# Optimization experiments

Hardware: AMD Instinct MI355X
Metric: run time of the kernel (lower is better)

The kernel has to match this reference:

```python
"""One layer of a hybrid autoregressive decoder trunk with Hymba-style parallel head groups.

Inputs (see setup_inputs): x (BATCH, SEQ, D_MODEL) float32 plus all learned parameters.
Output: (BATCH, SEQ, D_MODEL).

Per layer: h = h + W_out [GLA heads | sliding-window GQA heads](RMSNorm(h) W_in);
           h = h + W_2 relu(RMSNorm(h) W_1)^2.
16 learned meta tokens are prepended before the first layer and dropped after the final RMSNorm.
"""
import jax, jax.numpy as jnp
from jax import lax
import numpy as np

D_MODEL = 1024
BATCH = 2
SEQ = 8192
DEPTH = 1

N_META = 16
D_MIX = D_MODEL
GLA_HEADS = 4
GLA_DK = D_MIX // 4 // GLA_HEADS
GLA_DV = D_MIX // 2 // GLA_HEADS
GLA_RANK = 16
GLA_TAU = 16.0
GLA_CHUNK = 64
GLA_PAD = GLA_CHUNK - N_META
SWA_HEADS = 8
SWA_KV_HEADS = 2
SWA_GROUP = SWA_HEADS // SWA_KV_HEADS
SWA_HD = D_MIX // 2 // SWA_HEADS
SWA_WINDOW = 128
SWA_BLOCK = 128
ROPE_DIM = SWA_HD // 4
ROPE_THETA = 500000.0
D_FF = 4 * D_MODEL
EPS = 1e-5

IN_SIZES = (GLA_HEADS * GLA_DK,
            GLA_HEADS * GLA_DK,
            GLA_HEADS * GLA_DV,
            GLA_HEADS * GLA_DV,
            GLA_RANK,
            SWA_HEADS * SWA_HD,
            SWA_KV_HEADS * SWA_HD,
            SWA_KV_HEADS * SWA_HD)
D_IN = sum(IN_SIZES)


def rmsnorm(x, w):
    xf = x.astype(jnp.float32)
    y = xf * lax.rsqrt(jnp.mean(jnp.square(xf), axis=-1, keepdims=True) + EPS)
    return (y * w.astype(jnp.float32)).astype(x.dtype)


def partial_rope(x, pos):
    inv_freq = 1.0 / (ROPE_THETA ** (jnp.arange(0, ROPE_DIM, 2, dtype=jnp.float32) / ROPE_DIM))
    ang = pos.astype(jnp.float32)[:, None] * inv_freq[None, :]
    ang = jnp.concatenate([ang, ang], axis=-1)[:, None, :]
    cos, sin = jnp.cos(ang), jnp.sin(ang)
    xr = x[..., :ROPE_DIM].astype(jnp.float32)
    half = ROPE_DIM // 2
    rot = jnp.concatenate([-xr[..., half:], xr[..., :half]], axis=-1)
    xr = (xr * cos + rot * sin).astype(x.dtype)
    return jnp.concatenate([xr, x[..., ROPE_DIM:]], axis=-1)


def gla_chunk_step(S, inp):
    q, k, v, g = inp
    b = jnp.cumsum(g, axis=2)
    causal = jnp.tril(jnp.ones((GLA_CHUNK, GLA_CHUNK), dtype=bool))
    diff = b[:, :, :, None, :] - b[:, :, None, :, :]
    decay = jnp.exp(jnp.where(causal[None, None, :, :, None], diff, -jnp.inf))
    A = jnp.einsum('bhid,bhjd,bhijd->bhij', q, k, decay)
    o = (jnp.einsum('bhij,bhjv->bhiv', A, v)
         + jnp.einsum('bhid,bhdv->bhiv', q * jnp.exp(b), S))
    b_last = b[:, :, -1:, :]
    S = (jnp.exp(b_last[:, :, 0, :])[..., None] * S
         + jnp.einsum('bhjd,bhjv->bhdv', k * jnp.exp(b_last - b), v))
    return S, o


def gla_mixer(q, k, v, r, lr, w_gate_up, b_gate, gla_norm_w):
    B, L, _ = q.shape
    dtype = q.dtype
    g = jax.nn.log_sigmoid((lr @ w_gate_up + b_gate).astype(jnp.float32)) / GLA_TAU
    q = q.astype(jnp.float32).reshape(B, L, GLA_HEADS, GLA_DK) * (GLA_DK ** -0.5)
    k = k.astype(jnp.float32).reshape(B, L, GLA_HEADS, GLA_DK)
    v = v.astype(jnp.float32).reshape(B, L, GLA_HEADS, GLA_DV)
    g = g.reshape(B, L, GLA_HEADS, GLA_DK)
    pad = ((0, 0), (GLA_PAD, 0), (0, 0), (0, 0))
    Lp = L + GLA_PAD
    n_chunks = Lp // GLA_CHUNK

    def to_chunks(t):
        t = jnp.pad(t, pad).reshape(B, n_chunks, GLA_CHUNK, GLA_HEADS, t.shape[-1])
        return t.transpose(1, 0, 3, 2, 4)

    S0 = jnp.zeros((B, GLA_HEADS, GLA_DK, GLA_DV), jnp.float32)
    _, o = lax.scan(gla_chunk_step, S0, (to_chunks(q), to_chunks(k), to_chunks(v), to_chunks(g)))
    o = o.transpose(1, 0, 3, 2, 4).reshape(B, Lp, GLA_HEADS, GLA_DV)[:, GLA_PAD:]
    o = rmsnorm(o.astype(dtype), gla_norm_w)
    o = o * jax.nn.silu(r.reshape(B, L, GLA_HEADS, GLA_DV))
    return o.reshape(B, L, GLA_HEADS * GLA_DV)


def sink_softmax(scores, sink):
    sink_b = jnp.broadcast_to(sink, scores.shape[:-1] + (1,))
    p = jax.nn.softmax(jnp.concatenate([scores, sink_b], axis=-1), axis=-1)
    return p[..., :-1]


def swa_mixer(q, k, v, sinks, pos):
    B, L, _ = q.shape
    dtype = q.dtype
    q = partial_rope(q.reshape(B, L, SWA_HEADS, SWA_HD), pos) * (SWA_HD ** -0.5)
    k = partial_rope(k.reshape(B, L, SWA_KV_HEADS, SWA_HD), pos)
    v = v.reshape(B, L, SWA_KV_HEADS, SWA_HD)
    q = q.reshape(B, L, SWA_KV_HEADS, SWA_GROUP, SWA_HD)
    qm, qr = q[:, :N_META], q[:, N_META:]
    km, kr = k[:, :N_META], k[:, N_META:]
    vm, vr = v[:, :N_META], v[:, N_META:]
    sink = sinks.astype(jnp.float32).reshape(SWA_KV_HEADS, SWA_GROUP)

    sm = jnp.einsum('bqkgd,bjkd->bkgqj', qm, km).astype(jnp.float32)
    mmask = jnp.tril(jnp.ones((N_META, N_META), dtype=bool))
    pm = sink_softmax(jnp.where(mmask, sm, -jnp.inf), sink[None, :, :, None, None])
    om = jnp.einsum('bkgqj,bjkd->bqkgd', pm.astype(dtype), vm).reshape(B, N_META, SWA_HEADS * SWA_HD)

    S = L - N_META
    nb = S // SWA_BLOCK
    qb = qr.reshape(B, nb, SWA_BLOCK, SWA_KV_HEADS, SWA_GROUP, SWA_HD)

    def band(t):
        cur = t.reshape(B, nb, SWA_BLOCK, SWA_KV_HEADS, SWA_HD)
        prev = jnp.pad(t, ((0, 0), (SWA_BLOCK, 0), (0, 0), (0, 0)))[:, :S]
        prev = prev.reshape(B, nb, SWA_BLOCK, SWA_KV_HEADS, SWA_HD)
        return jnp.concatenate([prev, cur], axis=2)

    kw, vw = band(kr), band(vr)
    s_meta = jnp.einsum('bnqkgd,bjkd->bnkgqj', qb, km).astype(jnp.float32)
    s_win = jnp.einsum('bnqkgd,bnjkd->bnkgqj', qb, kw).astype(jnp.float32)
    rr = jnp.arange(SWA_BLOCK)[:, None]
    jj = jnp.arange(2 * SWA_BLOCK)[None, :]
    dist = SWA_BLOCK + rr - jj
    in_band = (dist >= 0) & (dist < SWA_WINDOW)
    blk = jnp.arange(nb)[:, None, None]
    wmask = in_band[None] & ((blk > 0) | (jj[None] >= SWA_BLOCK))
    s_win = jnp.where(wmask[None, :, None, None], s_win, -jnp.inf)
    p = sink_softmax(jnp.concatenate([s_meta, s_win], axis=-1),
                     sink[None, None, :, :, None, None]).astype(dtype)
    orr = (jnp.einsum('bnkgqj,bjkd->bnqkgd', p[..., :N_META], vm)
           + jnp.einsum('bnkgqj,bnjkd->bnqkgd', p[..., N_META:], vw))
    orr = orr.reshape(B, S, SWA_HEADS * SWA_HD)
    return jnp.concatenate([om, orr], axis=1)


def hybrid_layer(h, pos, norm_mix_w, w_in, w_gate_up, b_gate, gla_norm_w, sinks,
                 w_out, norm_ff_w, w_ff1, w_ff2):
    u = rmsnorm(h, norm_mix_w)
    proj = u @ w_in
    split_points = np.cumsum(IN_SIZES)[:-1].tolist()
    gq, gk, gv, gr, glr, sq, sk, sv = jnp.split(proj, split_points, axis=-1)
    o_gla = gla_mixer(gq, gk, gv, gr, glr, w_gate_up, b_gate, gla_norm_w)
    o_swa = swa_mixer(sq, sk, sv, sinks, pos)
    h = h + jnp.concatenate([o_gla, o_swa], axis=-1) @ w_out
    f = rmsnorm(h, norm_ff_w)
    return h + jnp.square(jax.nn.relu(f @ w_ff1)) @ w_ff2


def setup_inputs(seed: int = 0) -> dict:
    key = jax.random.key(seed)
    ks = jax.random.split(key, 14)
    f32 = jnp.float32
    nrm = lambda k, shape, s: jax.random.normal(k, shape, f32) * s
    return {
        "x": nrm(ks[0], (BATCH, SEQ, D_MODEL), 1.0),
        "meta_tokens": nrm(ks[1], (N_META, D_MODEL), 1.0),
        "norm_mix_w": 1.0 + nrm(ks[2], (DEPTH, D_MODEL), 0.02),
        "w_in": nrm(ks[3], (DEPTH, D_MODEL, D_IN), D_MODEL ** -0.5),
        "w_gate_up": nrm(ks[4], (DEPTH, GLA_RANK, GLA_HEADS * GLA_DK), GLA_RANK ** -0.5),
        "b_gate": nrm(ks[5], (DEPTH, GLA_HEADS * GLA_DK), 0.1),
        "gla_norm_w": 1.0 + nrm(ks[6], (DEPTH, GLA_DV), 0.02),
        "sinks": nrm(ks[7], (DEPTH, SWA_HEADS), 1.0),
        "w_out": nrm(ks[8], (DEPTH, D_MIX, D_MODEL), D_MIX ** -0.5),
        "norm_ff_w": 1.0 + nrm(ks[9], (DEPTH, D_MODEL), 0.02),
        "w_ff1": nrm(ks[10], (DEPTH, D_MODEL, D_FF), D_MODEL ** -0.5),
        "w_ff2": nrm(ks[11], (DEPTH, D_FF, D_MODEL), D_FF ** -0.5),
        "final_norm_w": 1.0 + nrm(ks[12], (D_MODEL,), 0.02),
    }


def reference(x, meta_tokens, norm_mix_w, w_in, w_gate_up, b_gate, gla_norm_w, sinks,
              w_out, norm_ff_w, w_ff1, w_ff2, final_norm_w):
    B = x.shape[0]
    meta = jnp.broadcast_to(meta_tokens[None].astype(x.dtype), (B, N_META, D_MODEL))
    h = jnp.concatenate([meta, x], axis=1)
    pos = jnp.arange(h.shape[1], dtype=jnp.int32)
    for layer in range(DEPTH):
        h = hybrid_layer(h, pos, norm_mix_w[layer], w_in[layer], w_gate_up[layer], b_gate[layer],
                         gla_norm_w[layer], sinks[layer], w_out[layer], norm_ff_w[layer],
                         w_ff1[layer], w_ff2[layer])
    return rmsnorm(h, final_norm_w)[:, N_META:]
```

## Files before the change

kernel.hip:

```cpp
#include <hip/hip_runtime.h>
#include <hip/hip_cooperative_groups.h>
#include <cstdio>
#include <cstdint>
namespace cg = cooperative_groups;
namespace pg8 {
#define PG8_LAS __attribute__((address_space(3)))
typedef unsigned short bf16_t;
typedef short bf16x8 __attribute__((ext_vector_type(8)));
typedef float f32x4 __attribute__((ext_vector_type(4)));
typedef unsigned u32x4 __attribute__((ext_vector_type(4)));
constexpr int BM = 256, BK = 64, HALF = 128, HTB = HALF * BK * 2  , STAGE_BYTES = 8 * HTB, NXCD = 8, WGM = 8;

__host__ __device__ __forceinline__ int lds_byte(int r, int c) { const int st = (r >> 4) * 2 + (c >> 5), rr = r & 15, cc = c & 31, ob = rr * 64 + cc * 2; return st * 1024 + (ob ^ (((ob >> 9) & 1) << 5)); }
__host__ __device__ __forceinline__ void stage_rc(int b, int& R, int& C) { const int st = b / 1024, sb = b % 1024, swz = sb ^ (((sb >> 9) & 1) << 5); R = (st >> 1) * 16 + swz / 64; C = (st & 1) * 32 + (swz % 64) / 2; }
__host__ __device__ __forceinline__ int perm32(int rho) { const int n = rho >> 4, i = rho & 15; return 8 * (i >> 2) + 4 * n + (i & 3); }

struct Unit { int pm, pn; };
struct Gemm { const bf16_t* A; const bf16_t* Bt; int M, N, K; };

struct StaticOrder {
    int nM, nN, nwg, G, c;
    __host__ __device__ void init(int M, int N, int G_, int c_) { nM = M / BM; nN = N / BM; nwg = nM * nN; G = G_; c = c_; }
    __host__ __device__ bool next(int i, Unit& u) const {
        const long L = (long)i * G + c; if (L >= nwg) return false;
// ... 97 lines not shown
            }
        }
        if constexpr (ALIGN_EPI) { if (wr == 0) PG8_BAR; }
        if constexpr (!Epi::AFTER_DRAIN) { E(acc, cur, wr, wc, fr, fq); S.done(cur); }
        if (!has_next) break;
#pragma unroll
        for (int a = 0; a < 2; ++a)
#pragma unroll
            for (int b = 0; b < 2; ++b)
#pragma unroll
                for (int m = 0; m < 4; ++m)
#pragma unroll
                    for (int n = 0; n < 2; ++n) acc[a][b][m][n] = (f32x4){0.f, 0.f, 0.f, 0.f};
        cur = nxt; cA = nA; cB = nB; ++ui;
        if constexpr (ALIGN_EPI) { if (wr == 1) PG8_BAR; }
    }
    PG8_WAIT_V(0);
    if constexpr (!ALIGN_EPI) { if (wr == 0) PG8_BAR; }
    PG8_BAR;
    if constexpr (Epi::AFTER_DRAIN) { E.fused(acc, cur, wr, wc, fr, fq, lds, wid, lane); S.done(cur); }
#undef PG8_SA
#undef PG8_SB
#undef PG8_STAGE
#undef PG8_LDA
#undef PG8_LDB
#undef PG8_MMA
#undef PG8_WAIT_V
#undef PG8_WAIT_L
#undef PG8_BAR
#undef PG8_SCHED
}
}

#ifndef MK_MULTI
#define MK_MULTI 0
#endif
constexpr int T = 8192, NBATCH = 2, M = NBATCH * T, D = 1024, FF = 4096, DIN = 2320, NIN = 2560, LDP = 2304, NMETA = 16, PMW = 1040;
constexpr int GQ = 0, GK = 256, GV = 512, GR = 1024, SQ = 1536, SK = 2048, SV = 2176;
constexpr float EPS = 1e-5f, LOG2E = 1.4426950408889634f;
constexpr size_t MiB = 1u << 20;
constexpr size_t WS_SSQ2 = 0, WS_SSQ3 = 65536, WS_PM = 131072, WS_ROPE = 262144;
constexpr size_t WS_WIN = 1 * MiB, WS_WO = 6 * MiB, WS_W1 = 8 * MiB, WS_W2 = 16 * MiB, WS_DC = 24 * MiB;
constexpr size_t WS_XN = 26 * MiB, WS_PROJ = 58 * MiB, WS_G = 130 * MiB, WS_DST = 146 * MiB, WS_ACT = 58 * MiB, WS_ST = 186 * MiB, WS_MIX = 202 * MiB, WS_END = 234 * MiB;
constexpr size_t WS_BAR = 25 * MiB, BAR_BYTES = 16384;
constexpr int LDS_BAR_OFF = 131072, LDS_BYTES = 131072 + 64;

typedef unsigned short bf16;
typedef short bf16x8 __attribute__((ext_vector_type(8)));
typedef float f32x4 __attribute__((ext_vector_type(4)));
typedef unsigned u32x4 __attribute__((ext_vector_type(4)));
typedef unsigned u32x2 __attribute__((ext_vector_type(2)));
using pg8::cvt_pk_bf16;

__device__ __forceinline__ float bf2f(unsigned short b) { return __uint_as_float((unsigned)b << 16); }
__device__ __forceinline__ float fexp(float x) { return __builtin_amdgcn_exp2f(x * LOG2E); }
__device__ __forceinline__ float wave_sum(float v) {
#pragma unroll
    for (int o = 1; o < 64; o <<= 1) v += __shfl_xor(v, o);
    return v;
}
__device__ __forceinline__ float logsig(float v) {
    const float e = __builtin_amdgcn_exp2f(-fabsf(v) * LOG2E);
    return fminf(v, 0.f) - __builtin_amdgcn_logf(1.f + e) * 0.6931471805599453f;
}
__device__ __forceinline__ u32x4 pack8(f32x4 a, f32x4 b) { u32x4 w; w.x = cvt_pk_bf16(a[0], a[1]); w.y = cvt_pk_bf16(a[2], a[3]); w.z = cvt_pk_bf16(b[0], b[1]); w.w = cvt_pk_bf16(b[2], b[3]); return w; }

// ... 127 lines not shown
#pragma unroll
            for (int m = 0; m < 4; ++m) { const int row = row0 + ai * HALF + m * 16; const size_t off = (size_t)row * 1024 + col0; float ss = 0.f;
#pragma unroll
                for (int bj = 0; bj < 2; ++bj) { const f32x4 x0 = *(const f32x4*)(base + off + bj * HALF), x1 = *(const f32x4*)(base + off + bj * HALF + 4);
                    const f32x4 h0 = acc[ai][bj][m][0] + x0, h1 = acc[ai][bj][m][1] + x1;
                    *(f32x4*)(out + off + bj * HALF) = h0; *(f32x4*)(out + off + bj * HALF + 4) = h1;
                    if (hb) { u32x4 w; w.x = cvt_pk_bf16(h0[0], h0[1]); w.y = cvt_pk_bf16(h0[2], h0[3]); w.z = cvt_pk_bf16(h1[0], h1[1]); w.w = cvt_pk_bf16(h1[2], h1[3]); *(u32x4*)(hb + off + bj * HALF) = w; }
                    ss += (h0[0] * h0[0] + h0[1] * h0[1]) + (h0[2] * h0[2] + h0[3] * h0[3]) + (h1[0] * h1[0] + h1[1] * h1[1]) + (h1[2] * h1[2] + h1[3] * h1[3]); }
                ss += __shfl_xor(ss, 16); ss += __shfl_xor(ss, 32);
                if (fq == 0) atomicAdd(ssq + row, ss); }
    }
};
struct EpiFF1 {
    static constexpr bool PERM = true, AFTER_DRAIN = false;
    bf16_t* O; const float* ssq;
    __device__ __forceinline__ void operator()(const f32x4 (&acc)[2][2][4][2], const Unit& u, int wr, int wc, int fr, int fq) const {
        const int row0 = u.pm * BM + wr * 64 + fr, col0 = u.pn * BM + wc * 32 + 8 * fq;
#pragma unroll
        for (int ai = 0; ai < 2; ++ai)
#pragma unroll
            for (int m = 0; m < 4; ++m) { const int row = row0 + ai * HALF + m * 16; const float rs = __builtin_amdgcn_rsqf(ssq[row] * (1.f / 1024.f) + 1e-5f);
                bf16_t* rowp = O + (size_t)row * 4096 + col0;
#pragma unroll
                for (int bj = 0; bj < 2; ++bj) { f32x4 v0 = acc[ai][bj][m][0] * rs, v1 = acc[ai][bj][m][1] * rs;
#pragma unroll
                    for (int e = 0; e < 4; ++e) { const float a = fmaxf(v0[e], 0.f), b = fmaxf(v1[e], 0.f); v0[e] = a * a; v1[e] = b * b; }
                    u32x4 w; w.x = cvt_pk_bf16(v0[0], v0[1]); w.y = cvt_pk_bf16(v0[2], v0[3]); w.z = cvt_pk_bf16(v1[0], v1[1]); w.w = cvt_pk_bf16(v1[2], v1[3]);
                    *(u32x4*)(rowp + bj * HALF) = w; } }
    }
};
}

__device__ __forceinline__ void p0_transpose_item(const float* W, int ldw, int K, const float* scale, bf16* WT, int src_col0, int dst_row0, int k0, float* scr, int lane) {
#pragma unroll 8
    for (int i = 0; i < 32; ++i) { const int kk = 2 * i + (lane >> 5); float v = W[(size_t)(k0 + kk) * ldw + src_col0 + (lane & 31)]; if (scale) v *= scale[k0 + kk]; scr[kk * 33 + (lane & 31)] = v; }
    asm volatile("s_waitcnt lgkmcnt(0)" ::: "memory");
    const int c = lane & 7;
#pragma unroll
    for (int j = 0; j < 4; ++j) { const int n = (lane >> 3) + 8 * j; const float* s = scr + (8 * c) * 33 + n;
        u32x4 o; o.x = cvt_pk_bf16(s[0 * 33], s[1 * 33]); o.y = cvt_pk_bf16(s[2 * 33], s[3 * 33]); o.z = cvt_pk_bf16(s[4 * 33], s[5 * 33]); o.w = cvt_pk_bf16(s[6 * 33], s[7 * 33]);
        *(u32x4*)(WT + (size_t)(dst_row0 + n) * K + k0 + 8 * c) = o; }
    asm volatile("s_waitcnt lgkmcnt(0)" ::: "memory");
}

__device__ __forceinline__ void p0_prologue(const Args& a, unsigned char* lds) {
    const int tid = threadIdx.x, lane = tid & 63, wave = tid >> 6, G = gridDim.x, blk = blockIdx.x;
    unsigned char* ws = a.ws;
    const float* x = a.in[0]; const float* meta = a.in[1]; const float* nmw = a.in[2]; const float* w_in = a.in[3]; const float* wgu = a.in[4];
    const float* w_out = a.in[8]; const float* nfw = a.in[9]; const float* w1 = a.in[10]; const float* w2 = a.in[11];
    bf16* WIN = (bf16*)(ws + WS_WIN); bf16* WO = (bf16*)(ws + WS_WO); bf16* W1 = (bf16*)(ws + WS_W1); bf16* W2 = (bf16*)(ws + WS_W2); bf16* XN = (bf16*)(ws + WS_XN);
    const int gtid = blk * 512 + tid, NT = G * 512;
    for (int e = gtid; e < 32768; e += NT) ((float*)(ws + WS_SSQ2))[e] = 0.f;
    for (int e = gtid; e < (T + NMETA) * 8; e += NT) { const int pos = e >> 3, i = e & 7;
        const float inv = exp2f(-(float)i * (18.931568569324174f * 0.125f)); const float ang = (float)pos * inv;
        double r = (double)ang * 0.15915494309189535; r -= floor(r); const float rf = (float)r;
        float* rp = (float*)(ws + WS_ROPE) + (size_t)pos * 16; rp[i] = __builtin_amdgcn_cosf(rf); rp[8 + i] = __builtin_amdgcn_sinf(rf); }
    if (blk < 17) {
        float* um = (float*)lds; float* red = (float*)(lds + 65536);
        for (int r = 2 * wave; r < 2 * wave + 2; ++r) { const f32x4* xr = (const f32x4*)(meta + (size_t)r * D) + lane; f32x4 v[4]; float s = 0.f;
#pragma unroll
            for (int j = 0; j < 4; ++j) { v[j] = xr[64 * j]; s += (v[j][0] * v[j][0] + v[j][1] * v[j][1]) + (v[j][2] * v[j][2] + v[j][3] * v[j][3]); }
            const float rstd = 1.0f / sqrtf(wave_sum(s) * (1.f / D) + EPS);
#pragma unroll
            for (int j = 0; j < 4; ++j) { const f32x4 w = ((const f32x4*)nmw)[lane + 64 * j]; ((f32x4*)(um + r * D))[lane + 64 * j] = v[j] * rstd * w; } }
        __syncthreads();
        const int col = tid & 63, ks = tid >> 6, j = 64 * blk + col; const bool valid = j < PMW;
        const int src = j < 768 ? 256 + j : (j < 784 ? 1536 + (j - 768) : 2064 + (j - 784));
        float acc[16];
#pragma unroll
        for (int r = 0; r < 16; ++r) acc[r] = 0.f;
        if (valid) for (int k = 128 * ks; k < 128 * ks + 128; k += 4) {
            const float w0 = w_in[(size_t)k * DIN + src], w1_ = w_in[(size_t)(k + 1) * DIN + src], w2_ = w_in[(size_t)(k + 2) * DIN + src], w3 = w_in[(size_t)(k + 3) * DIN + src];
#pragma unroll
            for (int r = 0; r < 16; ++r) { const f32x4 uv = *(const f32x4*)(um + r * D + k); acc[r] += (uv[0] * w0 + uv[1] * w1_) + (uv[2] * w2_ + uv[3] * w3); } }
#pragma unroll
        for (int r = 0; r < 16; ++r) red[(ks * 16 + r) * 64 + col] = acc[r];
        __syncthreads();
        for (int o = tid; o < 1024; o += 512) { const int r = o >> 6, c = o & 63; float s = 0.f;
#pragma unroll
            for (int k2 = 0; k2 < 8; ++k2) s += red[(k2 * 16 + r) * 64 + c];
            if (64 * blk + c < PMW) ((float*)(ws + WS_PM))[r * PMW + 64 * blk + c] = s; }
        __syncthreads();
    }
    for (int e = gtid; e < 256 * 128; e += NT) { const int n = e >> 7, k8 = e & 127; float wg[16];
#pragma unroll
        for (int r = 0; r < 16; ++r) wg[r] = wgu[r * 256 + n];
        float o[8];
#pragma unroll
        for (int kk = 0; kk < 8; ++kk) { const int k = 8 * k8 + kk; const f32x4* p = (const f32x4*)(w_in + (size_t)k * DIN + 1536); float s = 0.f;
#pragma unroll
            for (int q = 0; q < 4; ++q) { const f32x4 v = p[q]; s += (v[0] * wg[4 * q] + v[1] * wg[4 * q + 1]) + (v[2] * wg[4 * q + 2] + v[3] * wg[4 * q + 3]); }
            o[kk] = s * nmw[k]; }
        u32x4 w; w.x = cvt_pk_bf16(o[0], o[1]); w.y = cvt_pk_bf16(o[2], o[3]); w.z = cvt_pk_bf16(o[4], o[5]); w.w = cvt_pk_bf16(o[6], o[7]);
        *(u32x4*)(WIN + (size_t)(2304 + n) * D + 8 * k8) = w; }
    float* scr = (float*)lds + wave * 2112;
    const int gw = blk * 8 + wave, NGW = G * 8;
    constexpr int I_IN = 16 * 72, I_O = 16 * 32, I_1 = 16 * 128, I_2 = 64 * 32, NITEMS = I_IN + I_O + I_1 + I_2;
    for (int it = gw; it < NITEMS; it += NGW) { int r = it;
        if (r < I_IN) { const int kb = r / 72, nb = r % 72, dr = 32 * nb; p0_transpose_item(w_in, DIN, D, nmw, WIN, dr < 1536 ? dr : dr + 16, dr, 64 * kb, scr, lane); continue; } r -= I_IN;
        if (r < I_O) { const int kb = r / 32, nb = r % 32; p0_transpose_item(w_out, D, D, nullptr, WO, 32 * nb, 32 * nb, 64 * kb, scr, lane); continue; } r -= I_O;
        if (r < I_1) { const int kb = r / 128, nb = r % 128; p0_transpose_item(w1, FF, D, nfw, W1, 32 * nb, 32 * nb, 64 * kb, scr, lane); continue; } r -= I_1;
        { const int kb = r / 32, nb = r % 32; p0_transpose_item(w2, D, FF, nullptr, W2, 32 * nb, 32 * nb, 64 * kb, scr, lane); } }
    for (int m = gw; m < M; m += NGW) { const f32x4* xr = (const f32x4*)(x + (size_t)m * D) + lane; f32x4 v[4]; float s = 0.f;
#pragma unroll
        for (int j = 0; j < 4; ++j) { v[j] = xr[64 * j]; s += (v[j][0] * v[j][0] + v[j][1] * v[j][1]) + (v[j][2] * v[j][2] + v[j][3] * v[j][3]); }
        const float rstd = 1.0f / sqrtf(wave_sum(s) * (1.f / D) + EPS);
        u32x2* o8 = (u32x2*)(XN + (size_t)m * D) + lane;
#pragma unroll
        for (int j = 0; j < 4; ++j) { u32x2 w; w.x = cvt_pk_bf16(v[j][0] * rstd, v[j][1] * rstd); w.y = cvt_pk_bf16(v[j][2] * rstd, v[j][3] * rstd); o8[64 * j] = w; } }
}

__device__ __forceinline__ void swa_phase(const Args& a, unsigned char* lds) {
    const int tid = threadIdx.x, lane = tid & 63, w = tid >> 6, fr = lane & 15, fq = lane >> 4;
    unsigned char* ws = a.ws;
    const bf16* P = (const bf16*)(ws + WS_PROJ); const float* PM = (const float*)(ws + WS_PM); const float* rope = (const float*)(ws + WS_ROPE);
    bf16* MIX = (bf16*)(ws + WS_MIX); const float* sinks = a.in[7];
    bf16* KS = (bf16*)lds;
    bf16* VT = (bf16*)(lds + 39168);
    for (int unit = blockIdx.x; unit < 256; unit += gridDim.x) {
        const int b = unit >> 7, n = (unit >> 1) & 63, kv = unit & 1;
        const size_t tok0 = (size_t)b * T + 128 * n;
#pragma unroll
        for (int i = 0; i < 4; ++i) { const int c = tid + 512 * i, jj = c >> 3, dc = c & 7; u32x4 v = {0u, 0u, 0u, 0u};
            if (n > 0 || jj >= 128) v = *(const u32x4*)(P + ((long)tok0 - 128 + jj) * LDP + SK + 64 * kv + 8 * dc);
            *(u32x4*)(KS + (16 + jj) * 72 + 8 * dc) = v; }
        if (tid < 128) { const int t = tid >> 3, dc = tid & 7; const float* src = PM + t * PMW + 784 + 64 * kv;
            f32x4 x0 = *(const f32x4*)(src + 8 * dc), x1 = *(const f32x4*)(src + 8 * dc + 4);
            if (dc < 2) { const f32x4 p0 = *(const f32x4*)(src + 8 * (1 - dc)), p1 = *(const f32x4*)(src + 8 * (1 - dc) + 4); const float* rp = rope + t * 16;
                const f32x4 c0 = *(const f32x4*)rp, c1 = *(const f32x4*)(rp + 4), s0 = *(const f32x4*)(rp + 8), s1 = *(const f32x4*)(rp + 12); const float sgn = dc == 0 ? -1.f : 1.f;
                x0 = x0 * c0 + (p0 * s0) * sgn; x1 = x1 * c1 + (p1 * s1) * sgn; }
            *(u32x4*)(KS + t * 72 + 8 * dc) = pack8(x0, x1);
        } else if (tid < 256) { const int d = tid & 63, hf = (tid >> 6) & 1; const float* src = PM + (8 * hf) * PMW + 912 + 64 * kv + d; float v[8];
#pragma unroll
            for (int i = 0; i < 8; ++i) v[i] = src[i * PMW];
            u32x4 wv; wv.x = cvt_pk_bf16(v[0], v[1]); wv.y = cvt_pk_bf16(v[2], v[3]); wv.z = cvt_pk_bf16(v[4], v[5]); wv.w = cvt_pk_bf16(v[6], v[7]);
            *(u32x4*)(VT + d * 280 + 8 * hf) = wv; }
        { const int d = tid & 63, sg = tid >> 6; unsigned short vr[32];
            const bool ok = (n > 0 || sg >= 4); const bf16* vp = P + ((long)tok0 - 128 + 32 * sg) * LDP + SV + 64 * kv + d;
#pragma unroll
            for (int i = 0; i < 32; ++i) vr[i] = ok ? vp[(long)i * LDP] : (unsigned short)0;
#pragma unroll
            for (int q = 0; q < 4; ++q) { u32x4 wv; wv.x = vr[8 * q] | ((unsigned)vr[8 * q + 1] << 16); wv.y = vr[8 * q + 2] | ((unsigned)vr[8 * q + 3] << 16); wv.z = vr[8 * q + 4] | ((unsigned)vr[8 * q + 5] << 16); wv.w = vr[8 * q + 6] | ((unsigned)vr[8 * q + 7] << 16);
                *(u32x4*)(VT + d * 280 + 16 + 32 * sg + 8 * q) = wv; } }
        __syncthreads();
        const int gh = w >> 1, th = w & 1, qh = 4 * kv + gh; const float sink2 = sinks[qh] * LOG2E;
        for (int it = 0; it < 4; ++it) {
            const int r0 = 64 * th + 16 * it; const size_t qrow = tok0 + r0 + fr;
            bf16x8 qf[2];
#pragma unroll
            for (int kk = 0; kk < 2; ++kk) qf[kk] = *(const bf16x8*)(P + qrow * LDP + SQ + 64 * qh + 32 * kk + 8 * fq);
            f32x4 s[10];
#pragma unroll
            for (int tl = 0; tl < 10; ++tl) { const int krow0 = tl == 0 ? 0 : 16 + r0 + 16 * (tl - 1); f32x4 acc = {0.f, 0.f, 0.f, 0.f};
#pragma unroll
                for (int kk = 0; kk < 2; ++kk) { const bf16x8 kf = *(const bf16x8*)(KS + (krow0 + fr) * 72 + 32 * kk + 8 * fq); acc = __builtin_amdgcn_mfma_f32_16x16x32_bf16(kf, qf[kk], acc, 0, 0, 0); }
                s[tl] = acc; }
            float mx = sink2; const int rr = r0 + fr;
#pragma unroll
            for (int tl = 0; tl < 10; ++tl)
#pragma unroll
                for (int e = 0; e < 4; ++e) { float v = s[tl][e] * LOG2E;
                    if (tl > 0) { const int jj = r0 + 16 * (tl - 1) + 4 * fq + e, dist = 128 + rr - jj; const bool ok = dist >= 0 && dist < 128 && (n > 0 || jj >= 128); v = ok ? v : -INFINITY; }
                    s[tl][e] = v; mx = fmaxf(mx, v); }
            mx = fmaxf(mx, __shfl_xor(mx, 16)); mx = fmaxf(mx, __shfl_xor(mx, 32));
            float l = 0.f;
#pragma unroll
            for (int tl = 0; tl < 10; ++tl)
#pragma unroll
                for (int e = 0; e < 4; ++e) { const float p = __builtin_amdgcn_exp2f(s[tl][e] - mx); s[tl][e] = p; l += p; }
            l += __shfl_xor(l, 16); l += __shfl_xor(l, 32); l += __builtin_amdgcn_exp2f(sink2 - mx);
            const float rl = 1.0f / l;
            f32x4 o[4];
#pragma unroll
            for (int dt = 0; dt < 4; ++dt) o[dt] = (f32x4){0.f, 0.f, 0.f, 0.f};
#pragma unroll
            for (int pr = 0; pr < 5; ++pr) { const int ta = 2 * pr, tb = 2 * pr + 1;
                const int ka = ta == 0 ? 0 : 16 + r0 + 16 * (ta - 1), kb = 16 + r0 + 16 * (tb - 1);
                const u32x4 pw = pack8(s[ta], s[tb]); const bf16x8 pf = __builtin_bit_cast(bf16x8, pw);
#pragma unroll
                for (int dt = 0; dt < 4; ++dt) { const bf16* vrow = VT + (16 * dt + fr) * 280 + 4 * fq;
                    const u32x2 va = *(const u32x2*)(vrow + ka), vb = *(const u32x2*)(vrow + kb); const u32x4 vw = {va.x, va.y, vb.x, vb.y};
                    o[dt] = __builtin_amdgcn_mfma_f32_16x16x32_bf16(__builtin_bit_cast(bf16x8, vw), pf, o[dt], 0, 0, 0); } }
#pragma unroll
// ... 81 lines not shown
            for (int q = 0; q < 8; ++q) { ST[(ub + c0 + q) * 8192 + e] = (bf16)(cvt_pk_bf16(S, 0.f) & 0xffffu); S = dc[q] * S + ds[q]; } }
    }
}

__device__ __forceinline__ void gla_out_phase(const Args& a, unsigned char* lds) {
    const int tid = threadIdx.x, hb = tid >> 8, t256 = tid & 255, lane = tid & 63, w4 = (tid >> 6) & 3, fr = lane & 15, fq = lane >> 4;
    unsigned char* ws = a.ws;
    const bf16* P = (const bf16*)(ws + WS_PROJ); const float* G = (const float*)(ws + WS_G); const bf16* ST = (const bf16*)(ws + WS_ST); bf16* MIX = (bf16*)(ws + WS_MIX);
    const float* gnw = a.in[6];
    unsigned char* base = lds + hb * 47104;
    bf16* QS = (bf16*)base; bf16* KS = (bf16*)(base + 9216); bf16* VT = (bf16*)(base + 18432); bf16* AS = (bf16*)(base + 36864); float* tot = (float*)(base + 46080);
    for (int p = blockIdx.x; p < 512; p += gridDim.x) {
        const int v = 2 * p + hb, h = v & 3, c = (v >> 2) & 127, b = v >> 9; const size_t row0 = (size_t)b * T + 64 * c; const int uidx = (b * 4 + h) * 128 + c;
        bf16x8 sf[8][2];
        { const bf16* su = ST + (size_t)uidx * 8192;
#pragma unroll
            for (int jt = 0; jt < 8; ++jt)
#pragma unroll
                for (int kk = 0; kk < 2; ++kk) sf[jt][kk] = *(const bf16x8*)(su + (16 * jt + fr) * 64 + 32 * kk + 8 * fq); }
        const int i = t256 & 63, seg = t256 >> 6;
        float bc[16];
        { const float* gp = G + (row0 + 16 * seg) * 256 + 64 * h + i; float run = 0.f;
#pragma unroll
            for (int tt = 0; tt < 16; ++tt) { run += gp[tt * 256]; bc[tt] = run; } }
        tot[seg * 64 + i] = bc[15];
        unsigned short qr[16], kr[16];
        { const bf16* qp = P + (row0 + 16 * seg) * LDP + GQ + 64 * h + i;
#pragma unroll
            for (int tt = 0; tt < 16; ++tt) { qr[tt] = qp[(size_t)tt * LDP]; kr[tt] = qp[(size_t)tt * LDP + (GK - GQ)]; } }
        const int j = t256 & 127, sg = t256 >> 7; unsigned short vr[32];
        { const bf16* vp = P + (row0 + 32 * sg) * LDP + GV + 128 * h + j;
#pragma unroll
            for (int tt = 0; tt < 32; ++tt) vr[tt] = vp[(size_t)tt * LDP]; }
        __syncthreads();
        float off = 0.f;
#pragma unroll
        for (int s = 0; s < 3; ++s) { const float xv = tot[s * 64 + i]; if (s < seg) off += xv; }
#pragma unroll
        for (int tt = 0; tt < 16; ++tt) { const float bb = bc[tt] + off; const float qv = bf2f(qr[tt]) * fexp(bb), kv = bf2f(kr[tt]) * fexp(-bb);
            const unsigned w = cvt_pk_bf16(qv, kv); QS[(16 * seg + tt) * 72 + i] = (bf16)(w & 0xffffu); KS[(16 * seg + tt) * 72 + i] = (bf16)(w >> 16); }
#pragma unroll
        for (int q = 0; q < 4; ++q) { u32x4 wv; wv.x = vr[8 * q] | ((unsigned)vr[8 * q + 1] << 16); wv.y = vr[8 * q + 2] | ((unsigned)vr[8 * q + 3] << 16); wv.z = vr[8 * q + 4] | ((unsigned)vr[8 * q + 5] << 16); wv.w = vr[8 * q + 6] | ((unsigned)vr[8 * q + 7] << 16);
            *(u32x4*)(VT + j * 72 + 32 * sg + 8 * q) = wv; }
        __syncthreads();
        bf16x8 qa[2];
#pragma unroll
        for (int kk = 0; kk < 2; ++kk) qa[kk] = *(const bf16x8*)(QS + (16 * w4 + fr) * 72 + 32 * kk + 8 * fq);
#pragma unroll
        for (int st = 0; st < 4; ++st) { f32x4 acc = {0.f, 0.f, 0.f, 0.f};
#pragma unroll
            for (int kk = 0; kk < 2; ++kk) { const bf16x8 kb = *(const bf16x8*)(KS + (16 * st + fr) * 72 + 32 * kk + 8 * fq); acc = __builtin_amdgcn_mfma_f32_16x16x32_bf16(qa[kk], kb, acc, 0, 0, 0); }
#pragma unroll
            for (int r = 0; r < 4; ++r) { const int t = 16 * w4 + 4 * fq + r, s = 16 * st + fr; const float val = s <= t ? acc[r] : 0.f; AS[t * 72 + s] = (bf16)(cvt_pk_bf16(val, 0.f) & 0xffffu); } }
        __syncthreads();
        f32x4 o[8];
#pragma unroll
        for (int jt = 0; jt < 8; ++jt) o[jt] = (f32x4){0.f, 0.f, 0.f, 0.f};
#pragma unroll
        for (int kk = 0; kk < 2; ++kk) { const bf16x8 a1 = *(const bf16x8*)(AS + (16 * w4 + fr) * 72 + 32 * kk + 8 * fq);
#pragma unroll
            for (int jt = 0; jt < 8; ++jt) { const bf16x8 vb = *(const bf16x8*)(VT + (16 * jt + fr) * 72 + 32 * kk + 8 * fq);
                o[jt] = __builtin_amdgcn_mfma_f32_16x16x32_bf16(a1, vb, o[jt], 0, 0, 0); o[jt] = __builtin_amdgcn_mfma_f32_16x16x32_bf16(qa[kk], sf[jt][kk], o[jt], 0, 0, 0); } }
        float rs[4];
#pragma unroll
        for (int r = 0; r < 4; ++r) { float ss = 0.f;
#pragma unroll
            for (int jt = 0; jt < 8; ++jt) ss += o[jt][r] * o[jt][r];
            ss += __shfl_xor(ss, 1); ss += __shfl_xor(ss, 2); ss += __shfl_xor(ss, 4); ss += __shfl_xor(ss, 8);
            rs[r] = 1.0f / sqrtf(ss * (1.f / 128.f) + EPS); }
#pragma unroll
        for (int jt = 0; jt < 8; ++jt) { const int jc = 16 * jt + fr; const float gw_ = gnw[jc];
#pragma unroll
            for (int r = 0; r < 4; ++r) { const size_t row = row0 + 16 * w4 + 4 * fq + r; const float rg = bf2f(P[row * LDP + GR + 128 * h + jc]);
                const float sl = rg / (1.f + fexp(-rg)); const float val = o[jt][r] * rs[r] * gw_ * sl;
                MIX[row * D + 128 * h + jc] = (bf16)(cvt_pk_bf16(val, 0.f) & 0xffffu); } }
        __syncthreads();
    }
}

__device__ __forceinline__ void final_norm_phase(const Args& a) {
    const int tid = threadIdx.x, lane = tid & 63, wave = tid >> 6; const float* ssq = (const float*)(a.ws + WS_SSQ3); const float* fw = a.in[12];
    f32x4 w[4];
#pragma unroll
    for (int j = 0; j < 4; ++j) w[j] = ((const f32x4*)fw)[lane + 64 * j];
    for (int m = blockIdx.x * 8 + wave; m < M; m += gridDim.x * 8) { f32x4* xr = (f32x4*)(a.out + (size_t)m * D) + lane; const float rstd = 1.0f / sqrtf(ssq[m] * (1.f / D) + EPS);
#pragma unroll
        for (int j = 0; j < 4; ++j) xr[64 * j] = xr[64 * j] * rstd * w[j]; }
}

__global__ void __launch_bounds__(512, 2) hybrid_fwd(Args a) {
    extern __shared__ __attribute__((aligned(16))) unsigned char lds[];
    PG8_LAS unsigned char* lds3 = (PG8_LAS unsigned char*)lds;
    unsigned char* ws = a.ws; const int G = gridDim.x;
    const int lo = a.ph_lo, hi = a.ph_hi;
#define IN(k) (lo <= (k) && (k) < hi)
#if MK_MULTI
#define SEAM(k) do { } while (0)
#else
#define SEAM(k) do { if (IN(k) && IN((k) + 1)) xcd_barrier(bar); } while (0)
#endif
#if !MK_MULTI
    if (a.ph_hi > 1000) cg::this_grid().sync();
    volatile LAS unsigned* bst = (volatile LAS unsigned*)(lds3 + LDS_BAR_OFF);
    if (threadIdx.x < 16) bst[threadIdx.x] = 0u;
    __syncthreads();
    XcdBarrier bar = xcd_barrier_post((unsigned*)(ws + WS_BAR), bst);
#endif
    if (IN(0)) p0_prologue(a, lds);
    SEAM(0);
    if (IN(1)) { pg8::Gemm g{(const bf16*)(ws + WS_XN), (const bf16*)(ws + WS_WIN), M, NIN, D}; pg8::StaticOrder S; S.init(M, NIN, G, (int)blockIdx.x);
        pg8::EpiIn E{(bf16*)(ws + WS_PROJ), (float*)(ws + WS_G), a.in[5], (const float*)(ws + WS_ROPE)};
        pg8::gemm_phase<pg8::EpiIn, pg8::StaticOrder, true, true>(lds3, g, S, E); }
    SEAM(1);
    if (IN(2)) { swa_phase(a, lds); gla_local_phase(a, lds); }
    SEAM(2);
    if (IN(3)) gla_scan_phase(a);
    SEAM(3);
    if (IN(4)) gla_out_phase(a, lds);
    SEAM(4);
    if (IN(5)) { pg8::Gemm g{(const bf16*)(ws + WS_MIX), (const bf16*)(ws + WS_WO), M, D, D}; pg8::StaticOrder S; S.init(M, D, G, (int)blockIdx.x);
        pg8::EpiRes E{a.in[0], a.out, (bf16*)(ws + WS_XN), (float*)(ws + WS_SSQ2)};
        pg8::gemm_phase<pg8::EpiRes, pg8::StaticOrder, true, true>(lds3, g, S, E); }
    SEAM(5);
    if (IN(6)) { pg8::Gemm g{(const bf16*)(ws + WS_XN), (const bf16*)(ws + WS_W1), M, FF, D}; pg8::StaticOrder S; S.init(M, FF, G, (int)blockIdx.x);
        pg8::EpiFF1 E{(bf16*)(ws + WS_ACT), (const float*)(ws + WS_SSQ2)};
        pg8::gemm_phase<pg8::EpiFF1, pg8::StaticOrder, true, true>(lds3, g, S, E); }
    SEAM(6);
    if (IN(7)) { pg8::Gemm g{(const bf16*)(ws + WS_ACT), (const bf16*)(ws + WS_W2), M, D, FF}; pg8::StaticOrder S; S.init(M, D, G, (int)blockIdx.x);
        pg8::EpiRes E{a.out, a.out, nullptr, (float*)(ws + WS_SSQ3)};
        pg8::gemm_phase<pg8::EpiRes, pg8::StaticOrder, true, true>(lds3, g, S, E); }
    SEAM(7);
    if (IN(8)) final_norm_phase(a);
#undef IN
#undef SEAM
}

extern "C" void kernel_launch(void* const* d_in, const int* in_sizes, int n_in, void* d_out, int out_size, void* d_ws, size_t ws_size, hipStream_t stream) {
    static int grid = 0;
    if (grid == 0) {
        if (n_in != 13 || in_sizes[0] != M * D || out_size != M * D || ws_size < WS_END) { fprintf(stderr, "kernel_launch: unexpected shapes (n_in %d in0 %d out %d ws %zu)\n", n_in, n_in > 0 ? in_sizes[0] : -1, out_size, ws_size); grid = -1; return; }
        int dev = 0, cus = 0, per_cu = 0;
        (void)hipGetDevice(&dev); (void)hipDeviceGetAttribute(&cus, hipDeviceAttributeMultiprocessorCount, dev);
        if (hipFuncSetAttribute((const void*)hybrid_fwd, hipFuncAttributeMaxDynamicSharedMemorySize, LDS_BYTES) != hipSuccess) { fprintf(stderr, "kernel_launch: hipFuncSetAttribute failed\n"); grid = -1; return; }
        if (hipOccupancyMaxActiveBlocksPerMultiprocessor(&per_cu, (const void*)hybrid_fwd, 512, LDS_BYTES) != hipSuccess || per_cu < 1) { fprintf(stderr, "kernel_launch: occupancy query says %d\n", per_cu); per_cu = 1; }
        (void)hipGetLastError();
        grid = cus * 1;
        if (grid <= 0) grid = 256;
    }
    if (grid < 0) return;
    Args a{};
    for (int i = 0; i < 13; ++i) a.in[i] = (const float*)d_in[i];
    a.out = (float*)d_out; a.ws = (unsigned char*)d_ws;
#if MK_MULTI
    for (int ph = 0; ph < 9; ++ph) { a.ph_lo = ph; a.ph_hi = ph + 1; hipLaunchKernelGGL(hybrid_fwd, dim3(grid), dim3(512), LDS_BYTES, stream, a); }
#else
    a.ph_lo = 0; a.ph_hi = 9;
    if (hipMemsetAsync((char*)d_ws + WS_BAR, 0, BAR_BYTES, stream) != hipSuccess) { fprintf(stderr, "kernel_launch: memset of the barrier words failed\n"); return; }
// ... 6 lines not shown
```

Before: 638.2 us.

## Defer weight transposes and meta projection into GEMM-in phase, prefetch loads

Moves the meta-token projection and the W_out, W1 and W2 transposes out of the prologue into a tail that runs on the second half of the blocks after the input-projection GEMM. This shortens the critical prologue before the first GEMM, since those weights are only needed later. The transpose loop now batches its 32 loads in registers and applies the scale vector once per output. The SWA phase prefetches the next Q fragment and the GLA output phase preloads the gate values. The x RMSNorm loop processes four rows per iteration for more memory-level parallelism. Replication macros for per-phase timing are added but default to one repetition.

```diff
diff --git a/kernel.hip b/kernel.hip
--- a/kernel.hip
+++ b/kernel.hip
@@ -153,6 +153,27 @@
 }
 }
 
+#ifndef REP_P0
+#define REP_P0 1
+#endif
+#ifndef REP_P1
+#define REP_P1 1
+#endif
+#ifndef REP_P2S
+#define REP_P2S 1
+#endif
+#ifndef REP_P2G
+#define REP_P2G 1
+#endif
+#ifndef REP_P3
+#define REP_P3 1
+#endif
+#ifndef REP_P4
+#define REP_P4 1
+#endif
+#ifndef REP_P6
+#define REP_P6 1
+#endif
 #ifndef MK_MULTI
 #define MK_MULTI 0
 #endif
@@ -346,13 +367,19 @@
 }
 
 __device__ __forceinline__ void p0_transpose_item(const float* W, int ldw, int K, const float* scale, bf16* WT, int src_col0, int dst_row0, int k0, float* scr, int lane) {
-#pragma unroll 8
-    for (int i = 0; i < 32; ++i) { const int kk = 2 * i + (lane >> 5); float v = W[(size_t)(k0 + kk) * ldw + src_col0 + (lane & 31)]; if (scale) v *= scale[k0 + kk]; scr[kk * 33 + (lane & 31)] = v; }
+    float v[32];
+    const float* wp = W + (size_t)(k0 + (lane >> 5)) * ldw + src_col0 + (lane & 31);
+#pragma unroll
+    for (int i = 0; i < 32; ++i) v[i] = wp[(size_t)(2 * i) * ldw];
+#pragma unroll
+    for (int i = 0; i < 32; ++i) scr[(2 * i + (lane >> 5)) * 33 + (lane & 31)] = v[i];
     asm volatile("s_waitcnt lgkmcnt(0)" ::: "memory");
     const int c = lane & 7;
+    f32x4 sa = {1.f, 1.f, 1.f, 1.f}, sb = sa;
+    if (scale) { sa = *(const f32x4*)(scale + k0 + 8 * c); sb = *(const f32x4*)(scale + k0 + 8 * c + 4); }
 #pragma unroll
     for (int j = 0; j < 4; ++j) { const int n = (lane >> 3) + 8 * j; const float* s = scr + (8 * c) * 33 + n;
-        u32x4 o; o.x = cvt_pk_bf16(s[0 * 33], s[1 * 33]); o.y = cvt_pk_bf16(s[2 * 33], s[3 * 33]); o.z = cvt_pk_bf16(s[4 * 33], s[5 * 33]); o.w = cvt_pk_bf16(s[6 * 33], s[7 * 33]);
+        u32x4 o; o.x = cvt_pk_bf16(s[0 * 33] * sa[0], s[1 * 33] * sa[1]); o.y = cvt_pk_bf16(s[2 * 33] * sa[2], s[3 * 33] * sa[3]); o.z = cvt_pk_bf16(s[4 * 33] * sb[0], s[5 * 33] * sb[1]); o.w = cvt_pk_bf16(s[6 * 33] * sb[2], s[7 * 33] * sb[3]);
         *(u32x4*)(WT + (size_t)(dst_row0 + n) * K + k0 + 8 * c) = o; }
     asm volatile("s_waitcnt lgkmcnt(0)" ::: "memory");
 }
@@ -360,42 +387,14 @@
 __device__ __forceinline__ void p0_prologue(const Args& a, unsigned char* lds) {
     const int tid = threadIdx.x, lane = tid & 63, wave = tid >> 6, G = gridDim.x, blk = blockIdx.x;
     unsigned char* ws = a.ws;
-    const float* x = a.in[0]; const float* meta = a.in[1]; const float* nmw = a.in[2]; const float* w_in = a.in[3]; const float* wgu = a.in[4];
-    const float* w_out = a.in[8]; const float* nfw = a.in[9]; const float* w1 = a.in[10]; const float* w2 = a.in[11];
-    bf16* WIN = (bf16*)(ws + WS_WIN); bf16* WO = (bf16*)(ws + WS_WO); bf16* W1 = (bf16*)(ws + WS_W1); bf16* W2 = (bf16*)(ws + WS_W2); bf16* XN = (bf16*)(ws + WS_XN);
+    const float* x = a.in[0]; const float* nmw = a.in[2]; const float* w_in = a.in[3]; const float* wgu = a.in[4];
+    bf16* WIN = (bf16*)(ws + WS_WIN); bf16* XN = (bf16*)(ws + WS_XN);
     const int gtid = blk * 512 + tid, NT = G * 512;
     for (int e = gtid; e < 32768; e += NT) ((float*)(ws + WS_SSQ2))[e] = 0.f;
     for (int e = gtid; e < (T + NMETA) * 8; e += NT) { const int pos = e >> 3, i = e & 7;
         const float inv = exp2f(-(float)i * (18.931568569324174f * 0.125f)); const float ang = (float)pos * inv;
         double r = (double)ang * 0.15915494309189535; r -= floor(r); const float rf = (float)r;
         float* rp = (float*)(ws + WS_ROPE) + (size_t)pos * 16; rp[i] = __builtin_amdgcn_cosf(rf); rp[8 + i] = __builtin_amdgcn_sinf(rf); }
-    if (blk < 17) {
-        float* um = (float*)lds; float* red = (float*)(lds + 65536);
-        for (int r = 2 * wave; r < 2 * wave + 2; ++r) { const f32x4* xr = (const f32x4*)(meta + (size_t)r * D) + lane; f32x4 v[4]; float s = 0.f;
-#pragma unroll
-            for (int j = 0; j < 4; ++j) { v[j] = xr[64 * j]; s += (v[j][0] * v[j][0] + v[j][1] * v[j][1]) + (v[j][2] * v[j][2] + v[j][3] * v[j][3]); }
-            const float rstd = 1.0f / sqrtf(wave_sum(s) * (1.f / D) + EPS);
-#pragma unroll
-            for (int j = 0; j < 4; ++j) { const f32x4 w = ((const f32x4*)nmw)[lane + 64 * j]; ((f32x4*)(um + r * D))[lane + 64 * j] = v[j] * rstd * w; } }
-        __syncthreads();
-        const int col = tid & 63, ks = tid >> 6, j = 64 * blk + col; const bool valid = j < PMW;
-        const int src = j < 768 ? 256 + j : (j < 784 ? 1536 + (j - 768) : 2064 + (j - 784));
-        float acc[16];
-#pragma unroll
-        for (int r = 0; r < 16; ++r) acc[r] = 0.f;
-        if (valid) for (int k = 128 * ks; k < 128 * ks + 128; k += 4) {
-            const float w0 = w_in[(size_t)k * DIN + src], w1_ = w_in[(size_t)(k + 1) * DIN + src], w2_ = w_in[(size_t)(k + 2) * DIN + src], w3 = w_in[(size_t)(k + 3) * DIN + src];
-#pragma unroll
-            for (int r = 0; r < 16; ++r) { const f32x4 uv = *(const f32x4*)(um + r * D + k); acc[r] += (uv[0] * w0 + uv[1] * w1_) + (uv[2] * w2_ + uv[3] * w3); } }
-#pragma unroll
-        for (int r = 0; r < 16; ++r) red[(ks * 16 + r) * 64 + col] = acc[r];
-        __syncthreads();
-        for (int o = tid; o < 1024; o += 512) { const int r = o >> 6, c = o & 63; float s = 0.f;
-#pragma unroll
-            for (int k2 = 0; k2 < 8; ++k2) s += red[(k2 * 16 + r) * 64 + c];
-            if (64 * blk + c < PMW) ((float*)(ws + WS_PM))[r * PMW + 64 * blk + c] = s; }
-        __syncthreads();
-    }
     for (int e = gtid; e < 256 * 128; e += NT) { const int n = e >> 7, k8 = e & 127; float wg[16];
 #pragma unroll
         for (int r = 0; r < 16; ++r) wg[r] = wgu[r * 256 + n];
@@ -409,19 +408,64 @@
         *(u32x4*)(WIN + (size_t)(2304 + n) * D + 8 * k8) = w; }
     float* scr = (float*)lds + wave * 2112;
     const int gw = blk * 8 + wave, NGW = G * 8;
-    constexpr int I_IN = 16 * 72, I_O = 16 * 32, I_1 = 16 * 128, I_2 = 64 * 32, NITEMS = I_IN + I_O + I_1 + I_2;
-    for (int it = gw; it < NITEMS; it += NGW) { int r = it;
-        if (r < I_IN) { const int kb = r / 72, nb = r % 72, dr = 32 * nb; p0_transpose_item(w_in, DIN, D, nmw, WIN, dr < 1536 ? dr : dr + 16, dr, 64 * kb, scr, lane); continue; } r -= I_IN;
+    for (int it = gw; it < 16 * 72; it += NGW) { const int kb = it / 72, nb = it % 72, dr = 32 * nb; p0_transpose_item(w_in, DIN, D, nmw, WIN, dr < 1536 ? dr : dr + 16, dr, 64 * kb, scr, lane); }
+    for (int m0 = gw; m0 < M; m0 += 4 * NGW) { f32x4 v[4][4];
+#pragma unroll
+        for (int q = 0; q < 4; ++q) { const int m = m0 + q * NGW; if (m < M) { const f32x4* xr = (const f32x4*)(x + (size_t)m * D) + lane;
+#pragma unroll
+                for (int j = 0; j < 4; ++j) v[q][j] = xr[64 * j]; } }
+#pragma unroll
+        for (int q = 0; q < 4; ++q) { const int m = m0 + q * NGW; if (m < M) { float s = 0.f;
+#pragma unroll
+                for (int j = 0; j < 4; ++j) s += (v[q][j][0] * v[q][j][0] + v[q][j][1] * v[q][j][1]) + (v[q][j][2] * v[q][j][2] + v[q][j][3] * v[q][j][3]);
+                const float rstd = 1.0f / sqrtf(wave_sum(s) * (1.f / D) + EPS);
+                u32x2* o8 = (u32x2*)(XN + (size_t)m * D) + lane;
+#pragma unroll
+                for (int j = 0; j < 4; ++j) { u32x2 w; w.x = cvt_pk_bf16(v[q][j][0] * rstd, v[q][j][1] * rstd); w.y = cvt_pk_bf16(v[q][j][2] * rstd, v[q][j][3] * rstd); o8[64 * j] = w; } } } }
+}
+
+__device__ __forceinline__ void p1_tail(const Args& a, unsigned char* lds, int rank, int nr) {
+    const int tid = threadIdx.x, lane = tid & 63, wave = tid >> 6;
+    unsigned char* ws = a.ws;
+    const float* meta = a.in[1]; const float* nmw = a.in[2]; const float* w_in = a.in[3];
+    const float* w_out = a.in[8]; const float* nfw = a.in[9]; const float* w1 = a.in[10]; const float* w2 = a.in[11];
+    bf16* WO = (bf16*)(ws + WS_WO); bf16* W1 = (bf16*)(ws + WS_W1); bf16* W2 = (bf16*)(ws + WS_W2);
+    for (int cb = rank; cb < 65; cb += nr) {
+        float* um = (float*)lds; float* red = (float*)(lds + 65536);
+        for (int r = 2 * wave; r < 2 * wave + 2; ++r) { const f32x4* xr = (const f32x4*)(meta + (size_t)r * D) + lane; f32x4 v[4]; float s = 0.f;
+#pragma unroll
+            for (int j = 0; j < 4; ++j) { v[j] = xr[64 * j]; s += (v[j][0] * v[j][0] + v[j][1] * v[j][1]) + (v[j][2] * v[j][2] + v[j][3] * v[j][3]); }
+            const float rstd = 1.0f / sqrtf(wave_sum(s) * (1.f / D) + EPS);
+#pragma unroll
+            for (int j = 0; j < 4; ++j) { const f32x4 w = ((const f32x4*)nmw)[lane + 64 * j]; ((f32x4*)(um + r * D))[lane + 64 * j] = v[j] * rstd * w; } }
+        __syncthreads();
+        const int col = tid & 15, ks = tid >> 4, j = 16 * cb + col;
+        const int src = j < 768 ? 256 + j : (j < 784 ? 1536 + (j - 768) : 2064 + (j - 784));
+        float acc[16];
+#pragma unroll
+        for (int r = 0; r < 16; ++r) acc[r] = 0.f;
+        float wv[32];
+#pragma unroll
+        for (int k = 0; k < 32; ++k) wv[k] = w_in[(size_t)(32 * ks + k) * DIN + src];
+#pragma unroll
+        for (int k = 0; k < 32; k += 4) {
+#pragma unroll
+            for (int r = 0; r < 16; ++r) { const f32x4 uv = *(const f32x4*)(um + r * D + 32 * ks + k); acc[r] += (uv[0] * wv[k] + uv[1] * wv[k + 1]) + (uv[2] * wv[k + 2] + uv[3] * wv[k + 3]); } }
+#pragma unroll
+        for (int r = 0; r < 16; ++r) red[(ks * 16 + r) * 16 + col] = acc[r];
+        __syncthreads();
+        if (tid < 256) { const int r = tid >> 4, c = tid & 15; float s = 0.f;
+#pragma unroll
+            for (int k2 = 0; k2 < 32; ++k2) s += red[(k2 * 16 + r) * 16 + c];
+            ((float*)(ws + WS_PM))[r * PMW + 16 * cb + c] = s; }
+        __syncthreads();
+    }
+    float* scr = (float*)lds + wave * 2112;
+    constexpr int I_O = 16 * 32, I_1 = 16 * 128, I_2 = 64 * 32, NITEMS = I_O + I_1 + I_2;
+    for (int it = rank * 8 + wave; it < NITEMS; it += nr * 8) { int r = it;
         if (r < I_O) { const int kb = r / 32, nb = r % 32; p0_transpose_item(w_out, D, D, nullptr, WO, 32 * nb, 32 * nb, 64 * kb, scr, lane); continue; } r -= I_O;
         if (r < I_1) { const int kb = r / 128, nb = r % 128; p0_transpose_item(w1, FF, D, nfw, W1, 32 * nb, 32 * nb, 64 * kb, scr, lane); continue; } r -= I_1;
         { const int kb = r / 32, nb = r % 32; p0_transpose_item(w2, D, FF, nullptr, W2, 32 * nb, 32 * nb, 64 * kb, scr, lane); } }
-    for (int m = gw; m < M; m += NGW) { const f32x4* xr = (const f32x4*)(x + (size_t)m * D) + lane; f32x4 v[4]; float s = 0.f;
-#pragma unroll
-        for (int j = 0; j < 4; ++j) { v[j] = xr[64 * j]; s += (v[j][0] * v[j][0] + v[j][1] * v[j][1]) + (v[j][2] * v[j][2] + v[j][3] * v[j][3]); }
-        const float rstd = 1.0f / sqrtf(wave_sum(s) * (1.f / D) + EPS);
-        u32x2* o8 = (u32x2*)(XN + (size_t)m * D) + lane;
-#pragma unroll
-        for (int j = 0; j < 4; ++j) { u32x2 w; w.x = cvt_pk_bf16(v[j][0] * rstd, v[j][1] * rstd); w.y = cvt_pk_bf16(v[j][2] * rstd, v[j][3] * rstd); o8[64 * j] = w; } }
 }
 
 __device__ __forceinline__ void swa_phase(const Args& a, unsigned char* lds) {
@@ -434,6 +478,9 @@
     for (int unit = blockIdx.x; unit < 256; unit += gridDim.x) {
         const int b = unit >> 7, n = (unit >> 1) & 63, kv = unit & 1;
         const size_t tok0 = (size_t)b * T + 128 * n;
+        const int gh = w >> 1, th = w & 1, qh = 4 * kv + gh; const float sink2 = sinks[qh] * LOG2E;
+        const bf16* qbase = P + (tok0 + 64 * th + fr) * LDP + SQ + 64 * qh + 8 * fq;
+        bf16x8 qn0 = *(const bf16x8*)(qbase), qn1 = *(const bf16x8*)(qbase + 32);
 #pragma unroll
         for (int i = 0; i < 4; ++i) { const int c = tid + 512 * i, jj = c >> 3, dc = c & 7; u32x4 v = {0u, 0u, 0u, 0u};
             if (n > 0 || jj >= 128) v = *(const u32x4*)(P + ((long)tok0 - 128 + jj) * LDP + SK + 64 * kv + 8 * dc);
@@ -457,12 +504,11 @@
             for (int q = 0; q < 4; ++q) { u32x4 wv; wv.x = vr[8 * q] | ((unsigned)vr[8 * q + 1] << 16); wv.y = vr[8 * q + 2] | ((unsigned)vr[8 * q + 3] << 16); wv.z = vr[8 * q + 4] | ((unsigned)vr[8 * q + 5] << 16); wv.w = vr[8 * q + 6] | ((unsigned)vr[8 * q + 7] << 16);
                 *(u32x4*)(VT + d * 280 + 16 + 32 * sg + 8 * q) = wv; } }
         __syncthreads();
-        const int gh = w >> 1, th = w & 1, qh = 4 * kv + gh; const float sink2 = sinks[qh] * LOG2E;
+#pragma unroll 1
         for (int it = 0; it < 4; ++it) {
             const int r0 = 64 * th + 16 * it; const size_t qrow = tok0 + r0 + fr;
-            bf16x8 qf[2];
-#pragma unroll
-            for (int kk = 0; kk < 2; ++kk) qf[kk] = *(const bf16x8*)(P + qrow * LDP + SQ + 64 * qh + 32 * kk + 8 * fq);
+            bf16x8 qf[2]; qf[0] = qn0; qf[1] = qn1;
+            if (it < 3) { qn0 = *(const bf16x8*)(qbase + (size_t)(16 * (it + 1)) * LDP); qn1 = *(const bf16x8*)(qbase + (size_t)(16 * (it + 1)) * LDP + 32); }
             f32x4 s[10];
 #pragma unroll
             for (int tl = 0; tl < 10; ++tl) { const int krow0 = tl == 0 ? 0 : 16 + r0 + 16 * (tl - 1); f32x4 acc = {0.f, 0.f, 0.f, 0.f};
@@ -610,6 +656,11 @@
         { const bf16* vp = P + (row0 + 32 * sg) * LDP + GV + 128 * h + j;
 #pragma unroll
             for (int tt = 0; tt < 32; ++tt) vr[tt] = vp[(size_t)tt * LDP]; }
+        unsigned short rgv[8][4];
+#pragma unroll
+        for (int jt = 0; jt < 8; ++jt)
+#pragma unroll
+            for (int r = 0; r < 4; ++r) rgv[jt][r] = P[(row0 + 16 * w4 + 4 * fq + r) * LDP + GR + 128 * h + 16 * jt + fr];
         __syncthreads();
         float off = 0.f;
 #pragma unroll
@@ -649,7 +700,7 @@
 #pragma unroll
         for (int jt = 0; jt < 8; ++jt) { const int jc = 16 * jt + fr; const float gw_ = gnw[jc];
 #pragma unroll
-            for (int r = 0; r < 4; ++r) { const size_t row = row0 + 16 * w4 + 4 * fq + r; const float rg = bf2f(P[row * LDP + GR + 128 * h + jc]);
+            for (int r = 0; r < 4; ++r) { const size_t row = row0 + 16 * w4 + 4 * fq + r; const float rg = bf2f(rgv[jt][r]);
                 const float sl = rg / (1.f + fexp(-rg)); const float val = o[jt][r] * rs[r] * gw_ * sl;
                 MIX[row * D + 128 * h + jc] = (bf16)(cvt_pk_bf16(val, 0.f) & 0xffffu); } }
         __syncthreads();
@@ -684,23 +735,24 @@
     __syncthreads();
     XcdBarrier bar = xcd_barrier_post((unsigned*)(ws + WS_BAR), bst);
 #endif
-    if (IN(0)) p0_prologue(a, lds);
+    if (IN(0)) for (int rep = 0; rep < REP_P0; ++rep) { p0_prologue(a, lds); __syncthreads(); }
     SEAM(0);
-    if (IN(1)) { pg8::Gemm g{(const bf16*)(ws + WS_XN), (const bf16*)(ws + WS_WIN), M, NIN, D}; pg8::StaticOrder S; S.init(M, NIN, G, (int)blockIdx.x);
+    if (IN(1)) for (int rep = 0; rep < REP_P1; ++rep) { pg8::Gemm g{(const bf16*)(ws + WS_XN), (const bf16*)(ws + WS_WIN), M, NIN, D}; pg8::StaticOrder S; S.init(M, NIN, G, (int)blockIdx.x);
         pg8::EpiIn E{(bf16*)(ws + WS_PROJ), (float*)(ws + WS_G), a.in[5], (const float*)(ws + WS_ROPE)};
-        pg8::gemm_phase<pg8::EpiIn, pg8::StaticOrder, true, true>(lds3, g, S, E); }
+        pg8::gemm_phase<pg8::EpiIn, pg8::StaticOrder, true, true>(lds3, g, S, E);
+        { const int first = G / 2; if ((int)blockIdx.x >= first) p1_tail(a, lds, (int)blockIdx.x - first, G - first); } }
     SEAM(1);
-    if (IN(2)) { swa_phase(a, lds); gla_local_phase(a, lds); }
+    if (IN(2)) { for (int rep = 0; rep < REP_P2S; ++rep) swa_phase(a, lds); for (int rep = 0; rep < REP_P2G; ++rep) gla_local_phase(a, lds); }
     SEAM(2);
-    if (IN(3)) gla_scan_phase(a);
+    if (IN(3)) for (int rep = 0; rep < REP_P3; ++rep) gla_scan_phase(a);
     SEAM(3);
-    if (IN(4)) gla_out_phase(a, lds);
+    if (IN(4)) for (int rep = 0; rep < REP_P4; ++rep) gla_out_phase(a, lds);
     SEAM(4);
     if (IN(5)) { pg8::Gemm g{(const bf16*)(ws + WS_MIX), (const bf16*)(ws + WS_WO), M, D, D}; pg8::StaticOrder S; S.init(M, D, G, (int)blockIdx.x);
         pg8::EpiRes E{a.in[0], a.out, (bf16*)(ws + WS_XN), (float*)(ws + WS_SSQ2)};
         pg8::gemm_phase<pg8::EpiRes, pg8::StaticOrder, true, true>(lds3, g, S, E); }
     SEAM(5);
-    if (IN(6)) { pg8::Gemm g{(const bf16*)(ws + WS_XN), (const bf16*)(ws + WS_W1), M, FF, D}; pg8::StaticOrder S; S.init(M, FF, G, (int)blockIdx.x);
+    if (IN(6)) for (int rep = 0; rep < REP_P6; ++rep) { pg8::Gemm g{(const bf16*)(ws + WS_XN), (const bf16*)(ws + WS_W1), M, FF, D}; pg8::StaticOrder S; S.init(M, FF, G, (int)blockIdx.x);
         pg8::EpiFF1 E{(bf16*)(ws + WS_ACT), (const float*)(ws + WS_SSQ2)};
         pg8::gemm_phase<pg8::EpiFF1, pg8::StaticOrder, true, true>(lds3, g, S, E); }
     SEAM(6);
```

After: 583.0 us. 1.09x faster.
